# Kernel tuning notes

Measured on AMD Instinct MI355X. Metric: run time of the kernel, lower is better.

The kernel has to match this reference:

```python
import jax, jax.numpy as jnp
from jax import lax

D_MODEL = 1024
BATCH = 1
SEQ = 16384
DEPTH = 4

GRID_W = 64
CTX_LEN = 256
N_MIXERS = 4
CTX_READERS = (0, 2)
N_PER_MIXER = tuple((DEPTH - k + N_MIXERS - 1) // N_MIXERS for k in range(N_MIXERS))
N_MOD = 9
D_FF = 2816
EPS = 1e-6
Q_BLOCK = 128
MLA_HEADS = 8
MLA_Q_LORA = 384
MLA_KV_LORA = 256
MLA_NOPE = 128
MLA_ROPE = 64
MLA_V = 128
MLA_SCALE = (MLA_NOPE + MLA_ROPE) ** -0.5
ROPE_BASE = 10000.0
ROPE_PAIRS_PER_AXIS = MLA_ROPE // 4
POOL_WINDOWS = (2, 4, 8, 16)
POOL_GROUPS = 4
POOL_GROUP = D_MODEL // POOL_GROUPS
NA_HEADS = 16
NA_HEAD_DIM = D_MODEL // NA_HEADS
NA_ROWS = 8
NA_COLS = 16
NA_SCALE = NA_HEAD_DIM ** -0.5
CONV_WIDTH = 3


def rms_norm(x):
    xf = x.astype(jnp.float32)
    return (xf * lax.rsqrt(jnp.mean(xf * xf, axis=-1, keepdims=True) + EPS)).astype(x.dtype)


def modulate(x, shift, scale):
    return rms_norm(x) * (1 + scale) + shift


def ada_params(cond, w, b):
    m = jax.nn.silu(cond) @ w + b
    return jnp.split(m[:, None, :], N_MOD, axis=-1)


def swiglu(h, w_in, w_out):
    g, u = jnp.split(h @ w_in, 2, axis=-1)
    return (jax.nn.silu(g) * u) @ w_out


def axial_rope_angles(T):
    t = jnp.arange(T)
    row = (t // GRID_W).astype(jnp.float32)
    col = (t % GRID_W).astype(jnp.float32)
    freqs = ROPE_BASE ** (-jnp.arange(ROPE_PAIRS_PER_AXIS, dtype=jnp.float32) / ROPE_PAIRS_PER_AXIS)
    return jnp.concatenate([row[:, None] * freqs, col[:, None] * freqs], axis=-1)


def rope_2d(x, ang):
    shape = (1, ang.shape[0]) + (1,) * (x.ndim - 3) + (ang.shape[1],)
    cos = jnp.cos(ang).reshape(shape)
    sin = jnp.sin(ang).reshape(shape)
    xp = x.astype(jnp.float32).reshape(x.shape[:-1] + (-1, 2))
    x0, x1 = xp[..., 0], xp[..., 1]
    out = jnp.stack([x0 * cos - x1 * sin, x0 * sin + x1 * cos], axis=-1)
    return out.reshape(x.shape).astype(x.dtype)


def mla_attention(qn, qr, kn, kr, v):
    B, T, H, _ = qn.shape
    blk = min(Q_BLOCK, T)
    nb = T // blk

    def to_blocks(a):
        return jnp.moveaxis(a.reshape((B, nb, blk) + a.shape[2:]), 1, 0)

    def one_block(qs):
        qn_b, qr_b = qs
        s = (jnp.einsum('bqhd,bkhd->bhqk', qn_b, kn) + jnp.einsum('bqhr,bkr->bhqk', qr_b, kr)) * MLA_SCALE
        p = jax.nn.softmax(s.astype(jnp.float32), axis=-1).astype(v.dtype)
        return jnp.einsum('bhqk,bkhd->bqhd', p, v)

    o = lax.map(one_block, (to_blocks(qn), to_blocks(qr)))
    return jnp.moveaxis(o, 0, 1).reshape(B, T, H * MLA_V)


def mla_mixer(hx, hc, ang, ctx_out, w_dq, g_dq, w_uq, w_dkv, g_dkv, w_uk, w_uv, g_qn, g_qr, g_kn, g_kr, w_o):
    def queries(h):
        cq = rms_norm(h @ w_dq) * g_dq
        q = jnp.einsum('btr,rhd->bthd', cq, w_uq)
        return rms_norm(q[..., :MLA_NOPE]) * g_qn, rms_norm(q[..., MLA_NOPE:]) * g_qr

    def keys_values(h):
        kv = h @ w_dkv
        ckv = rms_norm(kv[..., :MLA_KV_LORA]) * g_dkv
        kn = rms_norm(jnp.einsum('btr,rhd->bthd', ckv, w_uk)) * g_kn
        kr = rms_norm(kv[..., MLA_KV_LORA:]) * g_kr
        v = jnp.einsum('btr,rhd->bthd', ckv, w_uv)
        return kn, kr, v

    qn, qr = queries(hx)
    qr = rope_2d(qr, ang)
    kn, kr, v = keys_values(hx)
    kr = rope_2d(kr, ang)
    kn_c, kr_c, v_c = keys_values(hc)
    o = mla_attention(qn, qr,
                      jnp.concatenate([kn_c, kn], axis=1),
                      jnp.concatenate([kr_c, kr], axis=1),
                      jnp.concatenate([v_c, v], axis=1))
    yx = o @ w_o
    yc = None
    if ctx_out:
        qn_c, qr_c = queries(hc)
        yc = mla_attention(qn_c, qr_c, kn_c, kr_c, v_c) @ w_o
    return yx, yc


def pool_mixer(h, w_pool, scale):
    B, T, D = h.shape
    hg = h.reshape(B, T, POOL_GROUPS, POOL_GROUP)
    hf = hg.astype(jnp.float32)
    cs = jnp.concatenate([jnp.zeros((B, 1, POOL_GROUPS, POOL_GROUP), jnp.float32), jnp.cumsum(hf, axis=1)], axis=1)
    t = jnp.arange(T)[:, None]
    half = jnp.array(POOL_WINDOWS, dtype=jnp.int32)[None, :] // 2
    lo = jnp.clip(t - half, 0, T)
    hi = jnp.clip(t + half, 0, T)
    g_idx = jnp.arange(POOL_GROUPS)
    win_sum = cs[:, hi, g_idx] - cs[:, lo, g_idx]
    mean = win_sum / (hi - lo).astype(jnp.float32)[None, :, :, None]
    y = (mean - hf).astype(h.dtype)
    return jnp.einsum('btgc,gcd->btgd', y, w_pool).reshape(B, T, D) * scale


def dense_attention(q, k, v, scale):
    s = jnp.einsum('bqhd,bkhd->bhqk', q, k) * scale
    p = jax.nn.softmax(s.astype(jnp.float32), axis=-1).astype(v.dtype)
    return jnp.einsum('bhqk,bkhd->bqhd', p, v)


def na_mixer(hx, hc, ctx_out, w_qkv, g_q, g_k, rpb, w_o):
    B, S, D = hx.shape
    rows = S // GRID_W
    kr_win = min(NA_ROWS, rows)
    w = w_qkv.reshape(D, 3, NA_HEADS, NA_HEAD_DIM)
    pl = jnp.einsum('btd,dnhe->btnhe', hx, w)
    q = rms_norm(pl[:, :, 0]) * g_q
    k = rms_norm(pl[:, :, 1]) * g_k
    v = pl[:, :, 2]
    pc = jnp.einsum('btd,dnhe->btnhe', hc, w[:, 1:])
    k_c = rms_norm(pc[:, :, 0]) * g_k
    v_c = pc[:, :, 1]

    qg = q.reshape(B, rows, GRID_W, NA_HEADS, NA_HEAD_DIM)
    kg = k.reshape(B, rows, GRID_W, NA_HEADS, NA_HEAD_DIM)
    vg = v.reshape(B, rows, GRID_W, NA_HEADS, NA_HEAD_DIM)
    cols = jnp.arange(GRID_W)
    col_start = jnp.clip(cols - NA_COLS // 2, 0, GRID_W - NA_COLS)
    col_idx = col_start[:, None] + jnp.arange(NA_COLS)[None, :]
    dc_idx = col_idx - cols[:, None] + (NA_COLS - 1)
    n_loc = kr_win * NA_COLS

    def one_row(r):
        rs = jnp.clip(r - kr_win // 2, 0, rows - kr_win)
        q_r = lax.dynamic_index_in_dim(qg, r, axis=1, keepdims=False)
        k_sel = lax.dynamic_slice_in_dim(kg, rs, kr_win, axis=1)[:, :, col_idx]
        v_sel = lax.dynamic_slice_in_dim(vg, rs, kr_win, axis=1)[:, :, col_idx]
        dr_idx = rs + jnp.arange(kr_win) - r + (NA_ROWS - 1)
        bias = rpb[:, dr_idx[:, None, None], dc_idx[None, :, :]].transpose(0, 2, 1, 3)
        s_loc = jnp.einsum('bqhd,biqjhd->bhqij', q_r, k_sel) * NA_SCALE + bias
        s_ctx = jnp.einsum('bqhd,bkhd->bhqk', q_r, k_c) * NA_SCALE
        s = jnp.concatenate([s_loc.reshape(B, NA_HEADS, GRID_W, n_loc), s_ctx], axis=-1)
        p = jax.nn.softmax(s.astype(jnp.float32), axis=-1).astype(v.dtype)
        p_loc = p[..., :n_loc].reshape(B, NA_HEADS, GRID_W, kr_win, NA_COLS)
        return (jnp.einsum('bhqij,biqjhd->bqhd', p_loc, v_sel)
                + jnp.einsum('bhqk,bkhd->bqhd', p[..., n_loc:], v_c))

    o = lax.map(one_row, jnp.arange(rows))
    yx = jnp.moveaxis(o, 0, 1).reshape(B, S, D) @ w_o
    yc = None
    if ctx_out:
        q_c = rms_norm(jnp.einsum('btd,dhe->bthe', hc, w[:, 0])) * g_q
        yc = dense_attention(q_c, k_c, v_c, NA_SCALE).reshape(hc.shape) @ w_o
    return yx, yc


def conv_mixer(h, w_in, w_conv, w_out):
    b_gate, c_gate, u = jnp.split(h @ w_in, 3, axis=-1)
    z = lax.conv_general_dilated(c_gate * u, w_conv[:, None, :], window_strides=(1,),
                                 padding=((CONV_WIDTH // 2, CONV_WIDTH // 2),),
                                 dimension_numbers=('NWC', 'WIO', 'NWC'),
                                 feature_group_count=h.shape[-1])
    return (b_gate * z) @ w_out


def setup_inputs(seed: int = 0) -> dict:
    key = jax.random.key(seed)
    ks = iter(jax.random.split(key, 40))
    D = D_MODEL
    nA, nB, nC, nD = N_PER_MIXER

    def nrm(shape, scale):
        return scale * jax.random.normal(next(ks), shape, jnp.float32)

    def gain(shape):
        return 1.0 + 0.02 * jax.random.normal(next(ks), shape, jnp.float32)

    return {
        "x": nrm((BATCH, SEQ, D), 1.0),
        "c": nrm((BATCH, D), 1.0),
        "ctx": nrm((BATCH, CTX_LEN, D), 1.0),
        "c_ctx": nrm((D,), 1.0),
        "mod_w": nrm((DEPTH, D, N_MOD * D), 0.5 * D ** -0.5),
        "mod_b": nrm((DEPTH, N_MOD * D), 0.01),
        "ffn_w_in": nrm((DEPTH, 2, D, 2 * D_FF), D ** -0.5),
        "ffn_w_out": nrm((DEPTH, 2, D_FF, D), D_FF ** -0.5),
        "mla_w_dq": nrm((nA, D, MLA_Q_LORA), D ** -0.5),
        "mla_g_dq": gain((nA, MLA_Q_LORA)),
        "mla_w_uq": nrm((nA, MLA_Q_LORA, MLA_HEADS, MLA_NOPE + MLA_ROPE), MLA_Q_LORA ** -0.5),
        "mla_w_dkv": nrm((nA, D, MLA_KV_LORA + MLA_ROPE), D ** -0.5),
        "mla_g_dkv": gain((nA, MLA_KV_LORA)),
        "mla_w_uk": nrm((nA, MLA_KV_LORA, MLA_HEADS, MLA_NOPE), MLA_KV_LORA ** -0.5),
        "mla_w_uv": nrm((nA, MLA_KV_LORA, MLA_HEADS, MLA_V), MLA_KV_LORA ** -0.5),
        "mla_g_qn": gain((nA, MLA_NOPE)),
        "mla_g_qr": gain((nA, MLA_ROPE)),
        "mla_g_kn": gain((nA, MLA_NOPE)),
        "mla_g_kr": gain((nA, MLA_ROPE)),
        "mla_w_o": nrm((nA, MLA_HEADS * MLA_V, D), (MLA_HEADS * MLA_V) ** -0.5),
        "pool_w": nrm((nB, POOL_GROUPS, POOL_GROUP, POOL_GROUP), POOL_GROUP ** -0.5),
        "pool_scale": 1.0 + 0.1 * jax.random.normal(next(ks), (nB, D), jnp.float32),
        "na_w_qkv": nrm((nC, D, 3 * NA_HEADS * NA_HEAD_DIM), D ** -0.5),
        "na_g_q": gain((nC, NA_HEAD_DIM)),
        "na_g_k": gain((nC, NA_HEAD_DIM)),
        "na_rpb": nrm((nC, NA_HEADS, 2 * NA_ROWS - 1, 2 * NA_COLS - 1), 0.1),
        "na_w_o": nrm((nC, NA_HEADS * NA_HEAD_DIM, D), (NA_HEADS * NA_HEAD_DIM) ** -0.5),
        "conv_w_in": nrm((nD, D, 3 * D), D ** -0.5),
        "conv_w": nrm((nD, CONV_WIDTH, D), CONV_WIDTH ** -0.5),
        "conv_w_out": nrm((nD, D, D), D ** -0.5),
    }


def reference(x, c, ctx, c_ctx, mod_w, mod_b, ffn_w_in, ffn_w_out,
              mla_w_dq, mla_g_dq, mla_w_uq, mla_w_dkv, mla_g_dkv, mla_w_uk, mla_w_uv,
              mla_g_qn, mla_g_qr, mla_g_kn, mla_g_kr, mla_w_o,
              pool_w, pool_scale,
              na_w_qkv, na_g_q, na_g_k, na_rpb, na_w_o,
              conv_w_in, conv_w, conv_w_out):
    B, S, _ = x.shape
    ang = axial_rope_angles(S)
    h_ctx = ctx
    for i in range(DEPTH):
        kind = i % N_MIXERS
        j = i // N_MIXERS
        reads_ctx = kind in CTX_READERS
        ctx_after = any((l % N_MIXERS) in CTX_READERS for l in range(i + 1, DEPTH))
        ctx_live = reads_ctx or ctx_after
        mx = ada_params(c, mod_w[i], mod_b[i])
        x = x + 0.5 * mx[2] * swiglu(modulate(x, mx[0], mx[1]), ffn_w_in[i, 0], ffn_w_out[i, 0])
        hx = modulate(x, mx[3], mx[4])
        hc = None
        if ctx_live:
# ... rest of the reference not shown
```

## Files before the change

kernel.hip:

```cpp
#include <hip/hip_runtime.h>
#include <hip/hip_cooperative_groups.h>
#include <cstdio>
#include <cstdint>
namespace cg = cooperative_groups;
__device__ __forceinline__ int opaque_tid() { int t = (int)threadIdx.x; asm volatile("" : "+v"(t)); return t; }
#define LAS __attribute__((address_space(3)))
#define XB_TMO      128
#define XB_XCNT(j)  (256  + 64 * (j))
#define XB_XSUB(j)  (1280 + 64 * (j))
#define XB_XGEN(j)  (2304 + 64 * (j))
#define XB_TOP      3328
#define XB_TOPGEN   3392
#define XCD_BAR_WORDS 3456
#define XB_SPIN_CAP (1u << 18)

__device__ __forceinline__ unsigned xb_ld(unsigned* p)              { return __hip_atomic_load(p, __ATOMIC_RELAXED, __HIP_MEMORY_SCOPE_AGENT); }
__device__ __forceinline__ unsigned xb_add(unsigned* p, unsigned v) { return __hip_atomic_fetch_add(p, v, __ATOMIC_RELAXED, __HIP_MEMORY_SCOPE_AGENT); }
__device__ __forceinline__ unsigned xb_xcc_id() { return (unsigned)__builtin_amdgcn_s_getreg((3 << 11) | 20) & 0xFu; }
#define XB_SPIN(cond, bar) do { unsigned _sp = 0; while (cond) { __builtin_amdgcn_s_sleep(1); \
    if ((++_sp & 255u) == 0u) { if (xb_ld(&(bar)[XB_TMO])) break; if (_sp > XB_SPIN_CAP) { atomicAdd(&(bar)[XB_TMO], 1u); break; } } } } while (0)

struct XcdBarrier {
    unsigned* bar; unsigned x;
    volatile LAS unsigned* st;
// ... 355 lines not shown

template <int K>
__device__ __forceinline__ void ctx_resid(LAS unsigned char* lds, const bf16_t* __restrict__ A, const bf16_t* __restrict__ Bt, const float* Xin, float* X,
                                          const float* __restrict__ gate, float coef) {
    const int tid = opaque_tid(), wave = tid >> 6, lane = tid & 63, fr = lane & 15, fq = lane >> 4;
    LAS float* part = (LAS float*)lds;
    constexpr int kw = K / 8;
    for (int p = blockIdx.x; p < 256; p += gridDim.x) {
        const int rb = p >> 4, cb = p & 15;
        f32x4 acc[4];
#pragma unroll
        for (int j = 0; j < 4; ++j) acc[j] = (f32x4){0.f, 0.f, 0.f, 0.f};
        const bf16_t* ap = A + (size_t)(16 * rb + fr) * K + wave * kw + 8 * fq;
        const bf16_t* bp = Bt + (size_t)(64 * cb + fr) * K + wave * kw + 8 * fq;
        const int erow = tid >> 5, ecol = (tid & 31) * 2; const size_t xo = (size_t)(16 * rb + erow) * D + 64 * cb + ecol;
        f32v2 xv = *(const f32v2*)(Xin + xo); const f32v2 gvv = *(const f32v2*)(gate + 64 * cb + ecol);
#pragma unroll
        for (int k = 0; k < kw; k += 32) {
            const bf16x8 a = *(const bf16x8*)(ap + k);
#pragma unroll
            for (int j = 0; j < 4; ++j) { const bf16x8 b = *(const bf16x8*)(bp + (size_t)(16 * j) * K + k); acc[j] = __builtin_amdgcn_mfma_f32_16x16x32_bf16(b, a, acc[j], 0, 0, 0); }
        }
#pragma unroll
        for (int j = 0; j < 4; ++j) *(LAS f32x4*)(part + (wave * 16 + fr) * 64 + 16 * j + 4 * fq) = acc[j];
        __syncthreads();
        { float s0 = 0.f, s1 = 0.f;
#pragma unroll
            for (int w = 0; w < 8; ++w) { const f32v2 v = *(const LAS f32v2*)(part + (w * 16 + erow) * 64 + ecol); s0 += v.x; s1 += v.y; }
            xv.x += coef * gvv.x * s0; xv.y += coef * gvv.y * s1; *(f32v2*)(X + xo) = xv; }
        __syncthreads();
    }
}

__device__ __forceinline__ void tr_item(const float* __restrict__ W, int ldw, int k0, int sc0, bf16_t* __restrict__ WT, int ldt, int dr0, int dc0,
                                        const float* __restrict__ scale, LAS float* scr, int lane) {
#pragma unroll 16
    for (int i = 0; i < 32; ++i) { const int kk = 2 * i + (lane >> 5); scr[kk * 33 + (lane & 31)] = W[(size_t)(k0 + kk) * ldw + sc0 + (lane & 31)]; }
    LDS_WAIT();
    const int c = lane & 7;
#pragma unroll
    for (int j = 0; j < 4; ++j) { const int n = (lane >> 3) + 8 * j; const LAS float* s = scr + (8 * c) * 33 + n;
        const float sc = scale ? scale[dr0 + n] : 1.f;
        u32x4 o; o.x = pk2(s[0 * 33] * sc, s[1 * 33] * sc); o.y = pk2(s[2 * 33] * sc, s[3 * 33] * sc); o.z = pk2(s[4 * 33] * sc, s[5 * 33] * sc); o.w = pk2(s[6 * 33] * sc, s[7 * 33] * sc);
        *(u32x4*)(WT + (size_t)(dr0 + n) * ldt + dc0 + k0 + 8 * c) = o; }
    LDS_WAIT();
}
struct ConvCtx { long base; int gw, ngw, lane; LAS float* scr; };
__device__ __forceinline__ void conv_job(ConvCtx& c, const float* W, int ldw, int K, int sc0, int ncols, bf16_t* WT, int ldt, int dr0, int dc0, const float* scale, int mode) {
    const int nblk = ncols / 32; const long n_items = (long)(K / 64) * nblk;
    long rem = ((long)c.gw - c.base) % c.ngw; if (rem < 0) rem += c.ngw;
    for (long g = c.base + rem; g < c.base + n_items; g += c.ngw) {
        const int it = (int)(g - c.base), kb = it / nblk, nb = it % nblk, n0 = 32 * nb;
        int src_col = sc0 + n0;
        if (mode == 1) { const int pn = n0 >> 8, bj = (n0 >> 7) & 1, j0 = n0 & 127; src_col = bj * DFF + 128 * pn + j0; }
        if (mode == 3) { const int pn = n0 >> 8, bj = (n0 >> 7) & 1, j0 = n0 & 127; src_col = sc0 + bj * 1024 + 128 * pn + j0; }
        if (mode == 2) { const int pn = n0 >> 8, bj = (n0 >> 7) & 1, wcc = (n0 >> 5) & 3; src_col = sc0 + (pn * 4 + wcc) * 64 + 32 * bj; }
        tr_item(W, ldw, 64 * kb, src_col, WT, ldt, dr0 + n0, dc0, scale, c.scr, c.lane);
    }
    c.base += n_items;
}

__device__ __forceinline__ void norm_phase(const float* __restrict__ Xc, const float* __restrict__ Xl, bf16_t* __restrict__ H, const float* __restrict__ modL, int i_shift, int i_scale, int row_begin) {
    const int tid_ = opaque_tid(), lane = tid_ & 63, gw = blockIdx.x * NWAVE + (tid_ >> 6), ngw = gridDim.x * NWAVE;
    for (int row = row_begin + gw; row < MT; row += ngw) {
        const float* mp = modL + (row >= CTX ? 9216 : 0);
        const f32x4* xr = (const f32x4*)(row >= CTX ? Xl + (size_t)(row - CTX) * D : Xc + (size_t)row * D) + lane;
// ... 92 lines not shown
#pragma unroll
            for (int i = 0; i < 8; ++i) ss += f[i] * f[i];
            ss += __shfl_xor(ss, 1); ss += __shfl_xor(ss, 2); ss += __shfl_xor(ss, 4);
            const float rinv = rsqrtf(ss * (1.f / 64.f) + EPS);
            const int seg = j * 8 + (lane >> 3);
            const bool isq = seg < 16; const int h = seg & 15;
            const float* g = isq ? g_q : g_k; const float sc = isq ? rinv * qscale : rinv;
            u32x4 w; w.x = pk2(f[0] * sc * g[e0], f[1] * sc * g[e0 + 1]); w.y = pk2(f[2] * sc * g[e0 + 2], f[3] * sc * g[e0 + 3]);
            w.z = pk2(f[4] * sc * g[e0 + 4], f[5] * sc * g[e0 + 5]); w.w = pk2(f[6] * sc * g[e0 + 6], f[7] * sc * g[e0 + 7]);
            *(u32x4*)((isq ? QN : KN) + ((size_t)h * MT + row) * 64 + e0) = w;
        }
    }
}
template <int G>
__device__ __forceinline__ void pool_group(const bf16_t* __restrict__ H, bf16_t* __restrict__ Y) {
    constexpr int HALF = 1 << G, W = 2 * HALF;
    const long n = (long)MT * 32, stride = (long)gridDim.x * NTHR;
    for (long idx = (long)blockIdx.x * NTHR + opaque_tid(); idx < n; idx += stride) {
        const int row = (int)(idx >> 5), ch = G * 32 + (int)(idx & 31);
        const int base = row >= CTX ? CTX : 0, T = row >= CTX ? SEQ : CTX, ts = row - base;
        const int lo = max(ts - HALF, 0), hi = min(ts + HALF, T);
        u32x4 v[W];
#pragma unroll
        for (int j = 0; j < W; ++j) { const int r = min(max(ts - HALF + j, 0), T - 1); v[j] = *((const u32x4*)(H + (size_t)(base + r) * D) + ch); }
        const u32x4 c = *((const u32x4*)(H + (size_t)row * D) + ch);
        float s[8] = {0, 0, 0, 0, 0, 0, 0, 0};
#pragma unroll
        for (int j = 0; j < W; ++j) { const int r = ts - HALF + j; const float wgt = (r >= lo && r < hi) ? 1.f : 0.f;
            s[0] += wgt * bf_lo(v[j].x); s[1] += wgt * bf_hi(v[j].x); s[2] += wgt * bf_lo(v[j].y); s[3] += wgt * bf_hi(v[j].y);
            s[4] += wgt * bf_lo(v[j].z); s[5] += wgt * bf_hi(v[j].z); s[6] += wgt * bf_lo(v[j].w); s[7] += wgt * bf_hi(v[j].w); }
        const float inv = 1.f / (float)(hi - lo);
        u32x4 w; w.x = pk2(s[0] * inv - bf_lo(c.x), s[1] * inv - bf_hi(c.x)); w.y = pk2(s[2] * inv - bf_lo(c.y), s[3] * inv - bf_hi(c.y));
        w.z = pk2(s[4] * inv - bf_lo(c.z), s[5] * inv - bf_hi(c.z)); w.w = pk2(s[6] * inv - bf_lo(c.w), s[7] * inv - bf_hi(c.w));
        *((u32x4*)(Y + (size_t)row * D) + ch) = w;
    }
}
__device__ __forceinline__ void pool_phase(const bf16_t* __restrict__ H, bf16_t* __restrict__ Y) {
    pool_group<0>(H, Y); pool_group<1>(H, Y); pool_group<2>(H, Y); pool_group<3>(H, Y);
}
__device__ __forceinline__ void conv_phase(const bf16_t* __restrict__ CU, const bf16_t* __restrict__ Bg, bf16_t* __restrict__ G, const float* __restrict__ cw) {
    const long n = (long)MT * 128, stride = (long)gridDim.x * NTHR;
    for (long idx = (long)CTX * 128 + (long)blockIdx.x * NTHR + opaque_tid(); idx < n; idx += stride) {
        const int row = (int)(idx >> 7), ch = (int)(idx & 127);
        float z[8] = {0, 0, 0, 0, 0, 0, 0, 0};
#pragma unroll
        for (int k = 0; k < 3; ++k) { const int r = row + k - 1;
            if (r >= CTX && r < MT) {
                const u32x4 c = *((const u32x4*)(CU + (size_t)r * D) + ch);
                const f32x4 w0 = *((const f32x4*)(cw + k * D) + 2 * ch), w1 = *((const f32x4*)(cw + k * D) + 2 * ch + 1);
                z[0] += w0.x * bf_lo(c.x); z[1] += w0.y * bf_hi(c.x); z[2] += w0.z * bf_lo(c.y); z[3] += w0.w * bf_hi(c.y);
                z[4] += w1.x * bf_lo(c.z); z[5] += w1.y * bf_hi(c.z); z[6] += w1.z * bf_lo(c.w); z[7] += w1.w * bf_hi(c.w); } }
        const u32x4 b = *((const u32x4*)(Bg + (size_t)row * D) + ch);
        u32x4 w; w.x = pk2(z[0] * bf_lo(b.x), z[1] * bf_hi(b.x)); w.y = pk2(z[2] * bf_lo(b.y), z[3] * bf_hi(b.y));
        w.z = pk2(z[4] * bf_lo(b.z), z[5] * bf_hi(b.z)); w.w = pk2(z[6] * bf_lo(b.w), z[7] * bf_hi(b.w));
        *((u32x4*)(G + (size_t)row * D) + ch) = w;
    }
}

template <int DQK, int DV, bool NA>
__device__ __forceinline__ void attn_phase(LAS unsigned char* lds, const bf16_t* __restrict__ Q, const bf16_t* __restrict__ Kf, const bf16_t* __restrict__ VT,
                                           bf16_t* __restrict__ O, const float* __restrict__ rpb, int H, bool with_ctx) {
    constexpr int KSTR = (DQK + 8) * 2, VSTR = (64 + 8) * 2, KBUF = 64 * KSTR, VBUF = DV * VSTR;
    constexpr int KCH = DQK / 8, NKL = 64 * KCH / NTHR, NVL = DV * 8 / NTHR, NKS = DQK / 16, NDV = DV / 32;
    constexpr int RPB_OFF = 2 * KBUF + 2 * VBUF;
    const int tid = opaque_tid(), wave = tid >> 6, lane = tid & 63, r = lane & 31, hh = lane >> 5;
    LAS float* rpbL = (LAS float*)(lds + RPB_OFF);
    const int nbig = 64 * H, nunits = with_ctx ? 65 * H : 64 * H;
// ... 71 lines not shown
#pragma unroll
                for (int d = 0; d < NDV; ++d)
#pragma unroll
                    for (int i = 0; i < 16; ++i) o[d][i] *= alpha;
#pragma unroll
                for (int kb = 0; kb < 2; ++kb)
#pragma unroll
                    for (int sx = 0; sx < 2; ++sx) {
                        u32x4 pw; pw.x = pk2(s[kb][8 * sx + 0], s[kb][8 * sx + 1]); pw.y = pk2(s[kb][8 * sx + 2], s[kb][8 * sx + 3]);
                        pw.z = pk2(s[kb][8 * sx + 4], s[kb][8 * sx + 5]); pw.w = pk2(s[kb][8 * sx + 6], s[kb][8 * sx + 7]);
                        const bf16x8 pb = __builtin_bit_cast(bf16x8, pw);
#pragma unroll
                        for (int d = 0; d < NDV; ++d) {
                            const LAS unsigned char* vp = lds + 2 * KBUF + cur * VBUF + (32 * d + r) * VSTR + (32 * kb + 16 * sx + 4 * hh) * 2;
                            const u32x2 v0 = *(const LAS u32x2*)vp, v1 = *(const LAS u32x2*)(vp + 16);
                            u32x4 vw; vw.x = v0.x; vw.y = v0.y; vw.z = v1.x; vw.w = v1.y;
                            o[d] = __builtin_amdgcn_mfma_f32_32x32x16_bf16(__builtin_bit_cast(bf16x8, vw), pb, o[d], 0, 0, 0);
                        }
                    }
            }
            if (t + 1 < NT) ATT_STORE(cur ^ 1);
            __syncthreads();
        }
        const float ltot = lsum + __shfl_xor(lsum, 32), inv = 1.f / ltot;
        bf16_t* orow = O + (size_t)qrow * (H * DV) + head * DV;
#pragma unroll
        for (int d = 0; d < NDV; ++d)
#pragma unroll
            for (int g = 0; g < 4; ++g) { u32x2 w; w.x = pk2(o[d][4 * g] * inv, o[d][4 * g + 1] * inv); w.y = pk2(o[d][4 * g + 2] * inv, o[d][4 * g + 3] * inv);
                *(u32x2*)(orow + 32 * d + 8 * g + 4 * hh) = w; }
#undef ATT_LOAD
#undef ATT_STORE
#undef TILE_ROW0
    }
}

__device__ __forceinline__ int swap23(int r) { return (r & ~12) | ((r & 4) << 1) | ((r & 8) >> 1); }
struct MlaOff { int ko1[8], ko2[4], vo[4]; };
constexpr int MLA_K1 = 0, MLA_K2 = 49152, MLA_V = 73728;
template <int SLOT, int KB> __device__ __forceinline__ void mla_s1(f32x16& sd, const f32x16& cinit, LAS unsigned char* lds, const MlaOff& F, const bf16x8 (&qf)[12]) {
    { const bf16x8 a = *(const LAS bf16x8*)(lds + F.ko1[0] + (SLOT * 16384 + KB * 8192)); sd = __builtin_amdgcn_mfma_f32_32x32x16_bf16(a, qf[0], cinit, 0, 0, 0); }
#pragma unroll
    for (int ks = 1; ks < 8; ++ks) { const bf16x8 a = *(const LAS bf16x8*)(lds + F.ko1[ks] + (SLOT * 16384 + KB * 8192)); sd = __builtin_amdgcn_mfma_f32_32x32x16_bf16(a, qf[ks], sd, 0, 0, 0); }
#pragma unroll
    for (int ks = 0; ks < 4; ++ks) { const bf16x8 a = *(const LAS bf16x8*)(lds + F.ko2[ks] + (SLOT * 8192 + KB * 4096)); sd = __builtin_amdgcn_mfma_f32_32x32x16_bf16(a, qf[8 + ks], sd, 0, 0, 0); }
}
template <int VS, int KB, int NS, int NKB>
__device__ __forceinline__ void mla_step(f32x16& sc, f32x16& sn, f32x16 (&o)[4], f32x16& negm, float& lsum, float& mxc, LAS unsigned char* lds, const MlaOff& F, const bf16x8 (&qf)[12]) {
    if (__any(mxc > 0.f)) { const float dlt = fmaxf(mxc, 0.f), alpha = __builtin_amdgcn_exp2f(-dlt); lsum *= alpha;
#pragma unroll
        for (int i = 0; i < 16; ++i) { negm[i] -= dlt; sc[i] -= dlt; }
#pragma unroll
        for (int d = 0; d < 4; ++d)
#pragma unroll
            for (int i = 0; i < 16; ++i) o[d][i] *= alpha; }
    mla_s1<NS, NKB>(sn, negm, lds, F, qf);
    float ps = 0.f;
#pragma unroll
    for (int i = 0; i < 16; ++i) { sc[i] = __builtin_amdgcn_exp2f(sc[i]); ps += sc[i]; }
    lsum += ps;
#pragma unroll
    for (int sx = 0; sx < 2; ++sx) {
        u32x4 pw; pw.x = pk2(sc[8 * sx + 0], sc[8 * sx + 1]); pw.y = pk2(sc[8 * sx + 2], sc[8 * sx + 3]); pw.z = pk2(sc[8 * sx + 4], sc[8 * sx + 5]); pw.w = pk2(sc[8 * sx + 6], sc[8 * sx + 7]);
        const bf16x8 pb = __builtin_bit_cast(bf16x8, pw);
#pragma unroll
        for (int d = 0; d < 4; ++d) { const bf16x8 va = *(const LAS bf16x8*)(lds + F.vo[2 * KB + sx] + (VS * 16384 + d * 4096)); o[d] = __builtin_amdgcn_mfma_f32_32x32x16_bf16(va, pb, o[d], 0, 0, 0); } }
// ... 93 lines not shown
#define P_MODL (WSP(float, WS_MOD) + (size_t)L * 2 * 9216)
template <int L>
__device__ __forceinline__ void layer_body(const XcdBarrier& bar, LAS unsigned char* lds, int& ph, const int lo, const int hi) {
    constexpr bool CTX_A = (L <= 2);
    constexpr bool CTX_B = (L <= 1);
    constexpr int RB_A = CTX_A ? 0 : CTX, M_A = CTX_A ? MT : SEQ;
    constexpr int RB_B = CTX_B ? 0 : CTX, M_B = CTX_B ? MT : SEQ;
    PHASE_BEGIN for (int rep = 0; rep < REP_NORM; ++rep) norm_phase((L == 0) ? ap->in[2] : P_X, (L == 0) ? ap->in[0] : P_X + (size_t)CTX * D, P_H, P_MODL, 0, 1, RB_A); PHASE_END
    PHASE_BEGIN for (int rep = 0; rep < REP_FFNIN; ++rep) { EpiSwiglu E{P_BIG, DFF, RB_A}; run_gemm(lds, P_H + (size_t)RB_A * D, WSP(bf16_t, WS_WIN) + (size_t)(2 * L) * 5632 * 1024, M_A, 2 * DFF, D, E, 0); } PHASE_END
    PHASE_BEGIN {
        const bf16_t* W = WSP(bf16_t, WS_WOUT) + (size_t)(2 * L) * 1024 * 2816;
        for (int rep = 1; rep < REP_FFNOUT; ++rep) { EpiResid E{P_X, WSP(float, WS_QF), P_MODL + 9216 + 2 * D, 0.5f, CTX, CTX, 0}; run_gemm(lds, P_BIG + (size_t)CTX * DFF, W, SEQ, D, DFF, E, 0); }
        { EpiResid E{(L == 0) ? ap->in[0] : P_X, P_X, P_MODL + 9216 + 2 * D, 0.5f, CTX, 0, (L == 0) ? CTX : 0}; run_gemm(lds, P_BIG + (size_t)CTX * DFF, W, SEQ, D, DFF, E, 0); }
        if (CTX_A) ctx_resid<DFF>(lds, P_BIG, W, (L == 0) ? ap->in[2] : P_X, P_X, P_MODL + 2 * D, 0.5f);
    } PHASE_END
    PHASE_BEGIN for (int rep = 0; rep < REP_NORM; ++rep) norm_phase(P_X, P_X + (size_t)CTX * D, P_H, P_MODL, 3, 4, RB_A); PHASE_END
    if (L == 0) {
        PHASE_BEGIN { EpiStore E{WSP(bf16_t, WS_DQKV), 768, 0}; run_gemm(lds, P_H, WSP(bf16_t, WS_MLA_DQKV), MT, 768, D, E, 0); } PHASE_END
        PHASE_BEGIN mla_na_phase(WSP(bf16_t, WS_DQKV), WSP(bf16_t, WS_CQN), WSP(bf16_t, WS_CKVN), P_KF, ap->in[9], ap->in[12], ap->in[18]); PHASE_END
        PHASE_BEGIN {
            { EpiStore E{P_BIG, 1536, 0}; run_gemm(lds, WSP(bf16_t, WS_CQN), WSP(bf16_t, WS_MLA_UQ), MT, 1536, 384, E, 0); }
            { EpiStore E{P_BIG + (size_t)MT * 1536, 1024, 0}; run_gemm(lds, WSP(bf16_t, WS_CKVN), WSP(bf16_t, WS_MLA_UK), MT, 1024, 256, E, 134); }
            { EpiStore E{P_VT, MT, 0}; run_gemm(lds, WSP(bf16_t, WS_MLA_UVT), WSP(bf16_t, WS_CKVN), 1024, MT, 256, E, 138); }
        } PHASE_END
        PHASE_BEGIN mla_nb_phase(P_BIG, P_BIG + (size_t)MT * 1536, P_QF, P_KF, ap->in[15], ap->in[16], ap->in[17], 0.07216878364870322f * LOG2E); PHASE_END
        PHASE_BEGIN attn_mla_phase(lds, P_QF, P_KF, P_VT, P_MIX); PHASE_END
    } else if (L == 1) {
        PHASE_BEGIN pool_phase(P_H, P_MIX); PHASE_END
    } else if (L == 2) {
        PHASE_BEGIN {
            { EpiNaQK E{P_QF, P_KF, ap->in[23], ap->in[24], 0.125f * LOG2E}; run_gemm(lds, P_H, WSP(bf16_t, WS_NA_QK), MT, 2048, D, E, 0); }
            { EpiStore E{P_VT, MT, 0}; run_gemm(lds, WSP(bf16_t, WS_NA_VT), P_H, 1024, MT, D, E, 8); }
        } PHASE_END
        PHASE_BEGIN attn_phase<64, 64, true>(lds, P_QF, P_KF, P_VT, P_MIX, ap->in[25], 16, false); PHASE_END
    } else {
        PHASE_BEGIN {
            { EpiMulPair E{P_BIG, D, CTX}; run_gemm(lds, P_H + (size_t)CTX * D, WSP(bf16_t, WS_CV_IN), SEQ, 2048, D, E, 0); }
            { EpiStore E{P_BIG + (size_t)MT * D, D, CTX}; run_gemm(lds, P_H + (size_t)CTX * D, WSP(bf16_t, WS_CV_IN) + (size_t)2048 * D, SEQ, D, D, E, 0); }
        } PHASE_END
        PHASE_BEGIN conv_phase(P_BIG, P_BIG + (size_t)MT * D, P_MIX, ap->in[28]); PHASE_END
    }
    PHASE_BEGIN {
        const size_t wo_off = (L == 0) ? WS_MLA_O : (L == 1) ? WS_POOL : (L == 2) ? WS_NA_O : WS_CV_OUT;
        { EpiResid E{P_X, P_X, P_MODL + 9216 + 5 * D, 1.0f, CTX, 0, 0}; run_gemm(lds, P_MIX + (size_t)CTX * D, WSP(bf16_t, wo_off), SEQ, D, D, E, 0); }
        if (CTX_B) ctx_resid<D>(lds, P_MIX, WSP(bf16_t, wo_off), P_X, P_X, P_MODL + 5 * D, 1.0f);
    } PHASE_END
    PHASE_BEGIN for (int rep = 0; rep < REP_NORM; ++rep) norm_phase(P_X, P_X + (size_t)CTX * D, P_H, P_MODL, 6, 7, RB_B); PHASE_END
    PHASE_BEGIN for (int rep = 0; rep < REP_FFNIN; ++rep) { EpiSwiglu E{P_BIG, DFF, RB_B}; run_gemm(lds, P_H + (size_t)RB_B * D, WSP(bf16_t, WS_WIN) + (size_t)(2 * L + 1) * 5632 * 1024, M_B, 2 * DFF, D, E, 0); } PHASE_END
    PHASE_BEGIN {
        const bf16_t* W = WSP(bf16_t, WS_WOUT) + (size_t)(2 * L + 1) * 1024 * 2816;
        { EpiResid E{P_X, (L == 3) ? ap->out : P_X, P_MODL + 9216 + 8 * D, 0.5f, CTX, (L == 3) ? CTX : 0, 0}; run_gemm(lds, P_BIG + (size_t)CTX * DFF, W, SEQ, D, DFF, E, 0); }
        if (CTX_B) ctx_resid<DFF>(lds, P_BIG, W, P_X, P_X, P_MODL + 8 * D, 0.5f);
    } if (L < 3 && ph + 1 < hi) xcd_barrier(bar); } ++ph;
}
__global__ void __launch_bounds__(NTHR, 2) fwd_megakernel(Args args_unused) {
    extern __shared__ __attribute__((aligned(16))) unsigned char lds_raw[];
    LAS unsigned char* lds = (LAS unsigned char*)lds_raw;
    cg::grid_group grid = cg::this_grid();
    int lo, hi; unsigned* barw; { ArgsP ap0 = get_args(); lo = ap0->ph_lo; hi = ap0->ph_hi; barw = (unsigned*)(ap0->ws + WS_BAR); }
    if (lo > hi) grid.sync();
    volatile LAS unsigned* bst = (volatile LAS unsigned*)(lds + 131072);
    if (threadIdx.x < 4) bst[threadIdx.x] = 0u;
    __syncthreads();
    const XcdBarrier bar = xcd_barrier_post(barw, bst);
    int ph = 0;

    PHASE_BEGIN
    for (int rep = 0; rep < REP_P0; ++rep) {
        const int tid = opaque_tid(), lane = tid & 63, wave = tid >> 6;
        bf16_t* WIN = WSP(bf16_t, WS_WIN); bf16_t* WOUT = WSP(bf16_t, WS_WOUT); bf16_t* W_DQKV = WSP(bf16_t, WS_MLA_DQKV); bf16_t* W_POOL = WSP(bf16_t, WS_POOL);
        ConvCtx c; c.base = 0; c.gw = blockIdx.x * NWAVE + wave; c.ngw = gridDim.x * NWAVE; c.lane = lane; c.scr = (LAS float*)(lds + wave * 16384);
        for (int lf = 0; lf < 8; ++lf) {
            conv_job(c, ap->in[6] + (size_t)lf * 1024 * 5632, 5632, 1024, 0, 5632, WIN + (size_t)lf * 5632 * 1024, 1024, 0, 0, nullptr, 1);
            conv_job(c, ap->in[7] + (size_t)lf * 2816 * 1024, 1024, 2816, 0, 1024, WOUT + (size_t)lf * 1024 * 2816, 2816, 0, 0, nullptr, 0);
        }
        conv_job(c, ap->in[8], 384, 1024, 0, 384, W_DQKV, 1024, 0, 0, nullptr, 0);
        conv_job(c, ap->in[11], 320, 1024, 0, 320, W_DQKV, 1024, 384, 0, nullptr, 0);
        conv_job(c, ap->in[10], 1536, 384, 0, 1536, WSP(bf16_t, WS_MLA_UQ), 384, 0, 0, nullptr, 0);
        conv_job(c, ap->in[13], 1024, 256, 0, 1024, WSP(bf16_t, WS_MLA_UK), 256, 0, 0, nullptr, 0);
        conv_job(c, ap->in[14], 1024, 256, 0, 1024, WSP(bf16_t, WS_MLA_UVT), 256, 0, 0, nullptr, 0);
        conv_job(c, ap->in[19], 1024, 1024, 0, 1024, WSP(bf16_t, WS_MLA_O), 1024, 0, 0, nullptr, 0);
        for (int g = 0; g < 4; ++g) conv_job(c, ap->in[20] + (size_t)g * 65536, 256, 256, 0, 256, W_POOL, 1024, g * 256, g * 256, ap->in[21], 0);
        conv_job(c, ap->in[22], 3072, 1024, 0, 2048, WSP(bf16_t, WS_NA_QK), 1024, 0, 0, nullptr, 2);
        conv_job(c, ap->in[22], 3072, 1024, 2048, 1024, WSP(bf16_t, WS_NA_VT), 1024, 0, 0, nullptr, 0);
        conv_job(c, ap->in[26], 1024, 1024, 0, 1024, WSP(bf16_t, WS_NA_O), 1024, 0, 0, nullptr, 0);
        conv_job(c, ap->in[27], 3072, 1024, 1024, 2048, WSP(bf16_t, WS_CV_IN), 1024, 0, 0, nullptr, 3);
        conv_job(c, ap->in[27], 3072, 1024, 0, 1024, WSP(bf16_t, WS_CV_IN), 1024, 2048, 0, nullptr, 0);
        conv_job(c, ap->in[29], 1024, 1024, 0, 1024, WSP(bf16_t, WS_CV_OUT), 1024, 0, 0, nullptr, 0);
        const long gt = (long)blockIdx.x * NTHR + tid, nt = (long)gridDim.x * NTHR;
        for (long i = gt; i < 64 * 128; i += nt) *((u32x4*)(W_DQKV + (size_t)704 * 1024) + i) = (u32x4){0u, 0u, 0u, 0u};
        for (long i = gt; i < 1024 * 128; i += nt) { const int row = (int)(i >> 7), ch = (int)(i & 127); if ((row >> 8) != (ch >> 5)) *((u32x4*)(W_POOL + (size_t)row * 1024) + ch) = (u32x4){0u, 0u, 0u, 0u}; }
        const float* mw = ap->in[4]; const float* cctx = ap->in[3]; const float* clat = ap->in[1]; const float* mb = ap->in[5]; float* MOD = WSP(float, WS_MOD);
        for (int it = blockIdx.x; it < 256; it += gridDim.x) {
            const int l = it >> 6, col0 = (it & 63) * 144, k0 = 128 * wave;
            f32x4 ac = (f32x4){0.f, 0.f, 0.f, 0.f}, al = (f32x4){0.f, 0.f, 0.f, 0.f};
            if (lane < 36) {
                const float* w = mw + ((size_t)l * 1024 + k0) * 9216 + col0 + 4 * lane;
#pragma unroll 8
                for (int k = 0; k < 128; ++k) { const f32x4 wv = *(const f32x4*)(w + (size_t)k * 9216);
                    const float cc = cctx[k0 + k], cl = clat[k0 + k];
                    const float sc = cc / (1.f + __expf(-cc)), sl = cl / (1.f + __expf(-cl));
                    ac += wv * sc; al += wv * sl; }
                LAS float* pp = (LAS float*)(lds + wave * 16384 + 12288);
                *(LAS f32x4*)(pp + 4 * lane) = ac; *(LAS f32x4*)(pp + 144 + 4 * lane) = al;
            }
            __syncthreads();
            if (tid < 288) { const int sidx = tid / 144, c = tid % 144; float a = mb[l * 9216 + col0 + c];
#pragma unroll
                for (int w8 = 0; w8 < 8; ++w8) a += *(const LAS float*)(lds + w8 * 16384 + 12288 + (sidx * 144 + c) * 4);
                MOD[((size_t)l * 2 + sidx) * 9216 + col0 + c] = a; }
            __syncthreads();
        }
    }
    PHASE_END

    layer_body<0>(bar, lds, ph, lo, hi);
    layer_body<1>(bar, lds, ph, lo, hi);
    layer_body<2>(bar, lds, ph, lo, hi);
    layer_body<3>(bar, lds, ph, lo, hi);
}

extern "C" void kernel_launch(void* const* d_in, const int* in_sizes, int n_in, void* d_out, int out_size, void* d_ws, size_t ws_size, hipStream_t stream) {
    static int grid_blocks = 0;
    if (grid_blocks == 0) {
// ... 19 lines not shown
```

Baseline: 4.849 ms.

## Use grouped pool projection GEMMs and a dedicated 2-D neighbourhood attention kernel

The pooling mixer's output projection was a dense 1024x1024 GEMM over a block-diagonal weight with zeroed off-diagonal blocks. It now stores pooled output per group and runs four 256x256 GEMMs plus a grouped context residual, skipping the zero blocks. The neighbourhood attention layer switches from the generic masked attention phase to a specialised kernel. That kernel streams only the key rows inside each query tile's 2-D window plus the context prefix, with the relative-position bias staged in LDS. This adds considerable complex indexing and masking logic, with some correctness risk.

```diff
diff --git a/kernel.hip b/kernel.hip
--- a/kernel.hip
+++ b/kernel.hip
@@ -411,6 +411,29 @@
     }
 }
 
+__device__ __forceinline__ void ctx_resid_pool(LAS unsigned char* lds, const bf16_t* __restrict__ Yg, const bf16_t* __restrict__ Wg, float* X, const float* __restrict__ gate) {
+    const int tid = opaque_tid(), wave = tid >> 6, lane = tid & 63, fr = lane & 15, fq = lane >> 4;
+    LAS float* part = (LAS float*)lds;
+    for (int p = blockIdx.x; p < 256; p += gridDim.x) {
+        const int g = p >> 6, rb = (p >> 2) & 15, cb = p & 3;
+        const int erow = tid >> 5, ecol = (tid & 31) * 2; const size_t xo = (size_t)(16 * rb + erow) * D + 256 * g + 64 * cb + ecol;
+        f32v2 xv = *(const f32v2*)(X + xo); const f32v2 gvv = *(const f32v2*)(gate + 256 * g + 64 * cb + ecol);
+        const bf16x8 a = *(const bf16x8*)(Yg + ((size_t)g * MT + 16 * rb + fr) * 256 + 32 * wave + 8 * fq);
+        f32x4 acc[4];
+#pragma unroll
+        for (int j = 0; j < 4; ++j) { const bf16x8 b = *(const bf16x8*)(Wg + ((size_t)g * 256 + 64 * cb + 16 * j + fr) * 256 + 32 * wave + 8 * fq);
+            acc[j] = __builtin_amdgcn_mfma_f32_16x16x32_bf16(b, a, (f32x4){0.f, 0.f, 0.f, 0.f}, 0, 0, 0); }
+#pragma unroll
+        for (int j = 0; j < 4; ++j) *(LAS f32x4*)(part + (wave * 16 + fr) * 64 + 16 * j + 4 * fq) = acc[j];
+        __syncthreads();
+        { float s0 = 0.f, s1 = 0.f;
+#pragma unroll
+            for (int w = 0; w < 8; ++w) { const f32v2 v = *(const LAS f32v2*)(part + (w * 16 + erow) * 64 + ecol); s0 += v.x; s1 += v.y; }
+            xv.x += gvv.x * s0; xv.y += gvv.y * s1; *(f32v2*)(X + xo) = xv; }
+        __syncthreads();
+    }
+}
+
 __device__ __forceinline__ void tr_item(const float* __restrict__ W, int ldw, int k0, int sc0, bf16_t* __restrict__ WT, int ldt, int dr0, int dc0,
                                         const float* __restrict__ scale, LAS float* scr, int lane) {
 #pragma unroll 16
@@ -569,7 +592,7 @@
         const float inv = 1.f / (float)(hi - lo);
         u32x4 w; w.x = pk2(s[0] * inv - bf_lo(c.x), s[1] * inv - bf_hi(c.x)); w.y = pk2(s[2] * inv - bf_lo(c.y), s[3] * inv - bf_hi(c.y));
         w.z = pk2(s[4] * inv - bf_lo(c.z), s[5] * inv - bf_hi(c.z)); w.w = pk2(s[6] * inv - bf_lo(c.w), s[7] * inv - bf_hi(c.w));
-        *((u32x4*)(Y + (size_t)row * D) + ch) = w;
+        *((u32x4*)(Y + ((size_t)G * MT + row) * 256) + (int)(idx & 31)) = w;
     }
 }
 __device__ __forceinline__ void pool_phase(const bf16_t* __restrict__ H, bf16_t* __restrict__ Y) {
@@ -707,6 +730,85 @@
 #undef ATT_LOAD
 #undef ATT_STORE
 #undef TILE_ROW0
+    }
+}
+
+__device__ __forceinline__ void attn_na16_phase(LAS unsigned char* lds, const bf16_t* __restrict__ Q, const bf16_t* __restrict__ Kf, const bf16_t* __restrict__ VT, bf16_t* __restrict__ O,
+                                                const float* __restrict__ rpb) {
+    constexpr int H = 16, HD = 64, KSTR = 144, VSTR = 144, KBUF = 64 * KSTR, VBUF = 64 * VSTR, RPB_OFF = 2 * KBUF + 2 * VBUF;
+    const int tid = opaque_tid(), wave = tid >> 6, lane = tid & 63, r = lane & 31, hh = lane >> 5;
+    LAS float* rpbL = (LAS float*)(lds + RPB_OFF);
+    const int cg_ = wave & 3, rp = wave >> 2, kc0 = min(max(16 * cg_ - 8, 0), 32);
+    for (int u = blockIdx.x; u < 64 * H; u += gridDim.x) {
+        const int b = u & 255, rnd = u >> 8, xcd = b & 7, slot = b >> 3, head = xcd + 8 * (rnd >> 1), qb = (rnd & 1) * 32 + slot;
+        const int r0 = 4 * qb, rlo = min(max(r0 - 4, 0), 248), rhi = min(max(r0 - 1, 0), 248) + 7, nloc = rhi - rlo + 1, NT = nloc + 4;
+        const int rq = r0 + 2 * rp + (r >> 4), cq = 16 * cg_ + (r & 15);
+        const int rs = min(max(rq - 4, 0), 248), cs = min(max(cq - 8, 0), 48);
+        const int wlo = min(max(r0 + 2 * rp - 4, 0), 248), whi = min(max(r0 + 2 * rp - 3, 0), 248) + 7;
+        const int qrow = CTX + 64 * rq + cq;
+        unsigned vmask = 0u;
+#pragma unroll
+        for (int i = 0; i < 16; ++i) { const int kc_ = kc0 + (i & 3) + 8 * (i >> 2) + 4 * hh; if (kc_ >= cs && kc_ < cs + 16) vmask |= 1u << i; }
+        const int dcb = kc0 + 4 * hh - cq + 15;
+        bf16x8 qf[4];
+#pragma unroll
+        for (int ks = 0; ks < 4; ++ks) qf[ks] = *(const bf16x8*)(Q + ((size_t)head * MT + qrow) * HD + 16 * ks + 8 * hh);
+        u32x4 kreg, vreg;
+#define NA_ROW0(t) ((t) < nloc ? CTX + 64 * (rlo + (t)) : 64 * ((t) - nloc))
+#define NA_LOAD(t) do { const int row0_ = NA_ROW0(t); kreg = *(const u32x4*)(Kf + ((size_t)head * MT + row0_ + (tid >> 3)) * HD + (tid & 7) * 8); \
+        vreg = *(const u32x4*)(VT + (size_t)(head * HD + (tid >> 3)) * MT + row0_ + (tid & 7) * 8); } while (0)
+#define NA_STORE(buf) do { *(LAS u32x4*)(lds + (buf) * KBUF + (tid >> 3) * KSTR + (tid & 7) * 16) = kreg; *(LAS u32x4*)(lds + 2 * KBUF + (buf) * VBUF + (tid >> 3) * VSTR + (tid & 7) * 16) = vreg; } while (0)
+        __syncthreads();
+        NA_LOAD(0); NA_STORE(0);
+        for (int i = tid; i < 15 * 31; i += NTHR) rpbL[64 + i] = rpb[head * (15 * 31) + i] * LOG2E;
+        __syncthreads();
+        float mrun = -INFINITY, lsum = 0.f;
+        f32x16 o[2];
+#pragma unroll
+        for (int d = 0; d < 2; ++d)
+#pragma unroll
+            for (int i = 0; i < 16; ++i) o[d][i] = 0.f;
+#define NA_BLOCK(koff, LOCAL) do { \
+        f32x16 s_; \
+        _Pragma("unroll") for (int i = 0; i < 16; ++i) s_[i] = 0.f; \
+        _Pragma("unroll") for (int ks = 0; ks < 4; ++ks) { const bf16x8 a_ = *(const LAS bf16x8*)(kb_ + ((koff) + r) * KSTR + (16 * ks + 8 * hh) * 2); s_ = __builtin_amdgcn_mfma_f32_32x32x16_bf16(a_, qf[ks], s_, 0, 0, 0); } \
+        if (LOCAL) { const bool rowok_ = (rr_ >= rs) && (rr_ < rs + 8); const LAS float* bp_ = rpbL + 64 + (rr_ - rq + 7) * 31 + dcb; \
+            _Pragma("unroll") for (int i = 0; i < 16; ++i) { const float bias_ = bp_[(i & 3) + 8 * (i >> 2)]; s_[i] = (rowok_ && ((vmask >> i) & 1u)) ? s_[i] + bias_ : -INFINITY; } } \
+        float mx_ = s_[0]; \
+        _Pragma("unroll") for (int i = 1; i < 16; ++i) mx_ = fmaxf(mx_, s_[i]); \
+        mx_ = fmaxf(mx_, __shfl_xor(mx_, 32)); \
+        const float mnew_ = fmaxf(mrun, mx_), msafe_ = (mnew_ == -INFINITY) ? 0.f : mnew_, alpha_ = __builtin_amdgcn_exp2f(mrun - msafe_); mrun = mnew_; \
+        float ps_ = 0.f; \
+        _Pragma("unroll") for (int i = 0; i < 16; ++i) { s_[i] = __builtin_amdgcn_exp2f(s_[i] - msafe_); ps_ += s_[i]; } \
+        lsum = lsum * alpha_ + ps_; \
+        _Pragma("unroll") for (int d = 0; d < 2; ++d) _Pragma("unroll") for (int i = 0; i < 16; ++i) o[d][i] *= alpha_; \
+        _Pragma("unroll") for (int sx = 0; sx < 2; ++sx) { \
+            u32x4 pw_; pw_.x = pk2(s_[8 * sx + 0], s_[8 * sx + 1]); pw_.y = pk2(s_[8 * sx + 2], s_[8 * sx + 3]); pw_.z = pk2(s_[8 * sx + 4], s_[8 * sx + 5]); pw_.w = pk2(s_[8 * sx + 6], s_[8 * sx + 7]); \
+            const bf16x8 pb_ = __builtin_bit_cast(bf16x8, pw_); \
+            _Pragma("unroll") for (int d = 0; d < 2; ++d) { const LAS unsigned char* vp_ = vb_ + (32 * d + r) * VSTR + ((koff) + 16 * sx + 4 * hh) * 2; \
+                const u32x2 v0_ = *(const LAS u32x2*)vp_, v1_ = *(const LAS u32x2*)(vp_ + 16); u32x4 vw_; vw_.x = v0_.x; vw_.y = v0_.y; vw_.z = v1_.x; vw_.w = v1_.y; \
+                o[d] = __builtin_amdgcn_mfma_f32_32x32x16_bf16(__builtin_bit_cast(bf16x8, vw_), pb_, o[d], 0, 0, 0); } } } while (0)
+        for (int t = 0; t < NT; ++t) {
+            const int cur = t & 1;
+            if (t + 1 < NT) NA_LOAD(t + 1);
+            const LAS unsigned char* kb_ = lds + cur * KBUF; const LAS unsigned char* vb_ = lds + 2 * KBUF + cur * VBUF;
+            const int rr_ = rlo + t;
+            if (t < nloc) { if (rr_ >= wlo && rr_ <= whi) NA_BLOCK(kc0, true); }
+            else { NA_BLOCK(0, false); NA_BLOCK(32, false); }
+            if (t + 1 < NT) NA_STORE(cur ^ 1);
+            __syncthreads();
+        }
+        const float ltot = lsum + __shfl_xor(lsum, 32), inv = 1.f / ltot;
+        bf16_t* orow = O + (size_t)qrow * (H * HD) + head * HD;
+#pragma unroll
+        for (int d = 0; d < 2; ++d)
+#pragma unroll
+            for (int g = 0; g < 4; ++g) { u32x2 w; w.x = pk2(o[d][4 * g] * inv, o[d][4 * g + 1] * inv); w.y = pk2(o[d][4 * g + 2] * inv, o[d][4 * g + 3] * inv);
+                *(u32x2*)(orow + 32 * d + 8 * g + 4 * hh) = w; }
+#undef NA_ROW0
+#undef NA_LOAD
+#undef NA_STORE
+#undef NA_BLOCK
     }
 }
 
@@ -866,7 +968,7 @@
             { EpiNaQK E{P_QF, P_KF, ap->in[23], ap->in[24], 0.125f * LOG2E}; run_gemm(lds, P_H, WSP(bf16_t, WS_NA_QK), MT, 2048, D, E, 0); }
             { EpiStore E{P_VT, MT, 0}; run_gemm(lds, WSP(bf16_t, WS_NA_VT), P_H, 1024, MT, D, E, 8); }
         } PHASE_END
-        PHASE_BEGIN attn_phase<64, 64, true>(lds, P_QF, P_KF, P_VT, P_MIX, ap->in[25], 16, false); PHASE_END
+        PHASE_BEGIN attn_na16_phase(lds, P_QF, P_KF, P_VT, P_MIX, ap->in[25]); PHASE_END
     } else {
         PHASE_BEGIN {
             { EpiMulPair E{P_BIG, D, CTX}; run_gemm(lds, P_H + (size_t)CTX * D, WSP(bf16_t, WS_CV_IN), SEQ, 2048, D, E, 0); }
@@ -876,8 +978,15 @@
     }
     PHASE_BEGIN {
         const size_t wo_off = (L == 0) ? WS_MLA_O : (L == 1) ? WS_POOL : (L == 2) ? WS_NA_O : WS_CV_OUT;
+        if (L == 1) {
+#pragma unroll
+            for (int g = 0; g < 4; ++g) { EpiResid E{P_X + g * 256, P_X + g * 256, P_MODL + 9216 + 5 * D + g * 256, 1.0f, CTX, 0, 0};
+                run_gemm(lds, P_MIX + ((size_t)g * MT + CTX) * 256, WSP(bf16_t, WS_POOL) + (size_t)g * 65536, SEQ, 256, 256, E, 64 * g); }
+            ctx_resid_pool(lds, P_MIX, WSP(bf16_t, WS_POOL), P_X, P_MODL + 5 * D);
+        } else {
         { EpiResid E{P_X, P_X, P_MODL + 9216 + 5 * D, 1.0f, CTX, 0, 0}; run_gemm(lds, P_MIX + (size_t)CTX * D, WSP(bf16_t, wo_off), SEQ, D, D, E, 0); }
         if (CTX_B) ctx_resid<D>(lds, P_MIX, WSP(bf16_t, wo_off), P_X, P_X, P_MODL + 5 * D, 1.0f);
+        }
     } PHASE_END
     PHASE_BEGIN for (int rep = 0; rep < REP_NORM; ++rep) norm_phase(P_X, P_X + (size_t)CTX * D, P_H, P_MODL, 6, 7, RB_B); PHASE_END
     PHASE_BEGIN for (int rep = 0; rep < REP_FFNIN; ++rep) { EpiSwiglu E{P_BIG, DFF, RB_B}; run_gemm(lds, P_H + (size_t)RB_B * D, WSP(bf16_t, WS_WIN) + (size_t)(2 * L + 1) * 5632 * 1024, M_B, 2 * DFF, D, E, 0); } PHASE_END
@@ -914,7 +1023,7 @@
         conv_job(c, ap->in[13], 1024, 256, 0, 1024, WSP(bf16_t, WS_MLA_UK), 256, 0, 0, nullptr, 0);
         conv_job(c, ap->in[14], 1024, 256, 0, 1024, WSP(bf16_t, WS_MLA_UVT), 256, 0, 0, nullptr, 0);
         conv_job(c, ap->in[19], 1024, 1024, 0, 1024, WSP(bf16_t, WS_MLA_O), 1024, 0, 0, nullptr, 0);
-        for (int g = 0; g < 4; ++g) conv_job(c, ap->in[20] + (size_t)g * 65536, 256, 256, 0, 256, W_POOL, 1024, g * 256, g * 256, ap->in[21], 0);
+        for (int g = 0; g < 4; ++g) conv_job(c, ap->in[20] + (size_t)g * 65536, 256, 256, 0, 256, W_POOL + (size_t)g * 65536, 256, 0, 0, ap->in[21] + g * 256, 0);
         conv_job(c, ap->in[22], 3072, 1024, 0, 2048, WSP(bf16_t, WS_NA_QK), 1024, 0, 0, nullptr, 2);
         conv_job(c, ap->in[22], 3072, 1024, 2048, 1024, WSP(bf16_t, WS_NA_VT), 1024, 0, 0, nullptr, 0);
         conv_job(c, ap->in[26], 1024, 1024, 0, 1024, WSP(bf16_t, WS_NA_O), 1024, 0, 0, nullptr, 0);
@@ -923,7 +1032,6 @@
         conv_job(c, ap->in[29], 1024, 1024, 0, 1024, WSP(bf16_t, WS_CV_OUT), 1024, 0, 0, nullptr, 0);
         const long gt = (long)blockIdx.x * NTHR + tid, nt = (long)gridDim.x * NTHR;
         for (long i = gt; i < 64 * 128; i += nt) *((u32x4*)(W_DQKV + (size_t)704 * 1024) + i) = (u32x4){0u, 0u, 0u, 0u};
-        for (long i = gt; i < 1024 * 128; i += nt) { const int row = (int)(i >> 7), ch = (int)(i & 127); if ((row >> 8) != (ch >> 5)) *((u32x4*)(W_POOL + (size_t)row * 1024) + ch) = (u32x4){0u, 0u, 0u, 0u}; }
         const float* mw = ap->in[4]; const float* cctx = ap->in[3]; const float* clat = ap->in[1]; const float* mb = ap->in[5]; float* MOD = WSP(float, WS_MOD);
         for (int it = blockIdx.x; it < 256; it += gridDim.x) {
             const int l = it >> 6, col0 = (it & 63) * 144, k0 = 128 * wave;
```

Result: no change. 4.770 ms (-1.6%).
